# Optimization experiments

Measured on AMD Instinct MI355X. Metric: run time of the kernel, lower is better.

Reference implementation:

```python
import math
import jax, jax.numpy as jnp
from jax import lax
import numpy as np

D_MODEL = 1024
BATCH = 4
SEQ = 4096
DEPTH = 1
DEC_BATCH = 16
DEC_SEQ = 16
PAST_LEN = 2048

CHUNK = 64
GLA_HEADS = 4
GLA_DK = 128
GLA_DV = 256
GLA_RANK = 16
GLA_TAU = 16.0
SWA_HEADS = 16
SWA_KV_HEADS = 4
SWA_HD = 64
SWA_GROUP = SWA_HEADS // SWA_KV_HEADS
WINDOW = 128
WIN_CHUNKS = WINDOW // CHUNK
SWA_KEYS = (WIN_CHUNKS + 1) * CHUNK
N_BUCKETS = 32
MAX_DISTANCE = 128
D_FF = 2816
EPS = 1e-6

GLA_QK = GLA_HEADS * GLA_DK
GLA_V = GLA_HEADS * GLA_DV
SWA_Q = SWA_HEADS * SWA_HD
SWA_KV = SWA_KV_HEADS * SWA_HD
IN_SPLITS = (GLA_QK, GLA_QK, GLA_V, GLA_V, GLA_RANK, SWA_Q, SWA_KV, SWA_KV, D_MODEL, D_MODEL)
IN_WIDTH = 2 * GLA_QK + 2 * GLA_V + GLA_RANK + SWA_Q + 2 * SWA_KV + 2 * D_MODEL


def rms_norm(x, g):
    xf = x.astype(jnp.float32)
    y = xf * lax.rsqrt(jnp.mean(xf * xf, axis=-1, keepdims=True) + EPS)
    return (y * g.astype(jnp.float32)).astype(x.dtype)


def swiglu_ffn(x, w_up, w_down):
    a, b = jnp.split(x @ w_up, 2, axis=-1)
    return (jax.nn.silu(a) * b) @ w_down


def t5_bucket(rel):
    nb = N_BUCKETS // 2
    ret = jnp.where(rel > 0, nb, 0)
    n = jnp.abs(rel)
    max_exact = nb // 2
    nf = jnp.maximum(n, 1).astype(jnp.float32)
    large = max_exact + (jnp.log(nf / max_exact) / math.log(MAX_DISTANCE / max_exact)
                         * (nb - max_exact)).astype(jnp.int32)
    large = jnp.minimum(large, nb - 1)
    return ret + jnp.where(n < max_exact, n, large)


def rel_pos_bias(rel_bias, qpos, kpos):
    bucket = t5_bucket(kpos[None, :] - qpos[:, None])
    b = jnp.transpose(rel_bias[bucket], (2, 0, 1)).astype(jnp.float32)
    return b.reshape(SWA_KV_HEADS, SWA_GROUP, qpos.shape[0], kpos.shape[0])


def window_mask(qpos, kpos):
    qc = (qpos // CHUNK)[..., :, None]
    kc = (kpos // CHUNK)[..., None, :]
    return (kpos[..., None, :] >= 0) & (kc <= qc) & (kc >= qc - WIN_CHUNKS)


def sink_attention(q, k, v, bias, sinks, mask):
    qg = q.reshape(q.shape[:-2] + (SWA_KV_HEADS, SWA_GROUP, SWA_HD))
    s = jnp.einsum('...qkgd,...skd->...kgqs', qg, k).astype(jnp.float32) * (SWA_HD ** -0.5) + bias
    s = jnp.where(mask, s, -jnp.inf)
    sink = sinks.astype(jnp.float32).reshape(SWA_KV_HEADS, SWA_GROUP, 1, 1)
    m = jnp.maximum(jnp.max(s, axis=-1, keepdims=True), sink)
    p = jnp.exp(s - m)
    probs = p / (jnp.sum(p, axis=-1, keepdims=True) + jnp.exp(sink - m))
    out = jnp.einsum('...kgqs,...skd->...qkgd', probs.astype(v.dtype), v)
    return out.reshape(out.shape[:-3] + (SWA_Q,))


def gla_chunk(S, q, k, v, g):
    L = q.shape[1]
    b = jnp.cumsum(g, axis=1)
    inter = jnp.einsum('blhk,bhkv->blhv', q * jnp.exp(b), S)
    causal = jnp.tril(jnp.ones((L, L), dtype=bool))[None, :, :, None, None]
    diff = b[:, :, None] - b[:, None, :]
    decay = jnp.exp(jnp.where(causal, diff, -jnp.inf))
    A = jnp.einsum('bthk,bshk,btshk->btsh', q, k, decay)
    intra = jnp.einsum('btsh,bshv->bthv', A, v)
    b_last = b[:, -1]
    k_dec = k * jnp.exp(b_last[:, None] - b)
    S_new = jnp.exp(b_last)[..., None] * S + jnp.einsum('bshk,bshv->bhkv', k_dec, v)
    return S_new, inter + intra


def mixer_project(h, w_in, gla_w_alpha, gla_b_alpha, q_norm, k_norm):
    lead = h.shape[:-1]
    offs = np.cumsum(IN_SPLITS)[:-1].tolist()
    gq, gk, gv, gr, ga, sq, sk, sv, gate_a, gate_b = jnp.split(h @ w_in, offs, axis=-1)
    f32 = jnp.float32
    q = gq.astype(f32).reshape(lead + (GLA_HEADS, GLA_DK)) * (GLA_DK ** -0.5)
    k = gk.astype(f32).reshape(lead + (GLA_HEADS, GLA_DK))
    v = gv.astype(f32).reshape(lead + (GLA_HEADS, GLA_DV))
    la = (jax.nn.log_sigmoid((ga @ gla_w_alpha + gla_b_alpha).astype(f32)) / GLA_TAU)
    la = la.reshape(lead + (GLA_HEADS, GLA_DK))
    sq = rms_norm(sq.reshape(lead + (SWA_HEADS, SWA_HD)), q_norm)
    sk = rms_norm(sk.reshape(lead + (SWA_KV_HEADS, SWA_HD)), k_norm)
    sv = sv.reshape(lead + (SWA_KV_HEADS, SWA_HD))
    return q, k, v, la, gr, sq, sk, sv, gate_a, gate_b


def mixer_merge(o_gla, gr, o_swa, gate_a, gate_b, gla_head_norm, w_branch, w_out):
    lead = o_swa.shape[:-1]
    o = rms_norm(o_gla, gla_head_norm).reshape(lead + (GLA_V,))
    o = (o * jax.nn.silu(gr.astype(jnp.float32))).astype(o_swa.dtype)
    y_a = o @ w_branch[:GLA_V]
    y_b = o_swa @ w_branch[GLA_V:]
    m = jax.nn.sigmoid(gate_a) * y_a + jax.nn.sigmoid(gate_b) * y_b
    return m @ w_out


def setup_inputs(seed: int = 0) -> dict:
    key = jax.random.key(seed)
    ks = jax.random.split(key, 24)
    f32 = jnp.float32

    def nrm(k, shape, scale):
        return jax.random.normal(k, shape, f32) * scale

    n_cache = min(WINDOW, PAST_LEN)
    return {
        "x_prompt": nrm(ks[0], (BATCH, SEQ, D_MODEL), 1.0),
        "x_sample": nrm(ks[1], (DEC_BATCH, DEC_SEQ, D_MODEL), 1.0),
        "cache_swa_k": nrm(ks[2], (DEPTH, DEC_BATCH, n_cache, SWA_KV_HEADS, SWA_HD), 1.0),
        "cache_swa_v": nrm(ks[3], (DEPTH, DEC_BATCH, n_cache, SWA_KV_HEADS, SWA_HD), 1.0),
        "state_gla": nrm(ks[4], (DEPTH, DEC_BATCH, GLA_HEADS, GLA_DK, GLA_DV), 0.5),
        "ffn1_norm": 1.0 + nrm(ks[5], (DEPTH, D_MODEL), 0.02),
        "ffn1_w_up": nrm(ks[6], (DEPTH, D_MODEL, 2 * D_FF), D_MODEL ** -0.5),
        "ffn1_w_down": nrm(ks[7], (DEPTH, D_FF, D_MODEL), D_FF ** -0.5),
        "mix_norm": 1.0 + nrm(ks[8], (DEPTH, D_MODEL), 0.02),
        "w_in": nrm(ks[9], (DEPTH, D_MODEL, IN_WIDTH), D_MODEL ** -0.5),
        "gla_w_alpha": nrm(ks[10], (DEPTH, GLA_RANK, GLA_QK), GLA_RANK ** -0.5),
        "gla_b_alpha": nrm(ks[11], (DEPTH, GLA_QK), 0.1),
        "gla_head_norm": 1.0 + nrm(ks[12], (DEPTH, GLA_DV), 0.02),
        "q_norm": 1.0 + nrm(ks[13], (DEPTH, SWA_HD), 0.02),
        "k_norm": 1.0 + nrm(ks[14], (DEPTH, SWA_HD), 0.02),
        "attn_sinks": nrm(ks[15], (DEPTH, SWA_HEADS), 0.5),
        "rel_bias": nrm(ks[16], (N_BUCKETS, SWA_HEADS), 0.1),
        "w_branch": nrm(ks[17], (DEPTH, GLA_V + SWA_Q, D_MODEL), GLA_V ** -0.5),
        "w_out": nrm(ks[18], (DEPTH, D_MODEL, D_MODEL), D_MODEL ** -0.5),
        "ffn2_norm": 1.0 + nrm(ks[19], (DEPTH, D_MODEL), 0.02),
        "ffn2_w_up": nrm(ks[20], (DEPTH, D_MODEL, 2 * D_FF), D_MODEL ** -0.5),
        "ffn2_w_down": nrm(ks[21], (DEPTH, D_FF, D_MODEL), D_FF ** -0.5),
        "final_norm": 1.0 + nrm(ks[22], (DEPTH, D_MODEL), 0.02),
    }


def reference(x_prompt, x_sample, cache_swa_k, cache_swa_v, state_gla,
              ffn1_norm, ffn1_w_up, ffn1_w_down, mix_norm, w_in, gla_w_alpha, gla_b_alpha,
              gla_head_norm, q_norm, k_norm, attn_sinks, rel_bias, w_branch, w_out,
              ffn2_norm, ffn2_w_up, ffn2_w_down, final_norm):
    B, S, _ = x_prompt.shape
    NC = S // CHUNK
    DB, L, _ = x_sample.shape
    n_cache = cache_swa_k.shape[2]

    q_loc = jnp.arange(CHUNK)
    k_loc = jnp.arange(SWA_KEYS) - WIN_CHUNKS * CHUNK
    blk = jnp.arange(NC)[:, None] * CHUNK
    mask_p = window_mask(blk + q_loc[None], blk + k_loc[None])[None, :, None, None]
    bias_p = rel_pos_bias(rel_bias, q_loc, k_loc)
    qpos_s = PAST_LEN + jnp.arange(L)
    kpos_s = jnp.concatenate([PAST_LEN - n_cache + jnp.arange(n_cache), qpos_s])
    mask_s = window_mask(qpos_s, kpos_s)
    bias_s = rel_pos_bias(rel_bias, qpos_s, kpos_s)

    def to_chunks(t):
        return jnp.moveaxis(t.reshape((B, NC, CHUNK) + t.shape[2:]), 1, 0)

    def gla_body(state, inp):
        return gla_chunk(state, *inp)

    xp, xs = x_prompt, x_sample
    kp_l, vp_l, sp_l, ks_l, vs_l, ss_l = [], [], [], [], [], []
    for l in range(DEPTH):
        xp = xp + 0.5 * swiglu_ffn(rms_norm(xp, ffn1_norm[l]), ffn1_w_up[l], ffn1_w_down[l])
        xs = xs + 0.5 * swiglu_ffn(rms_norm(xs, ffn1_norm[l]), ffn1_w_up[l], ffn1_w_down[l])

        q, k, v, la, gr, sq, sk, sv, ga, gb = mixer_project(
            rms_norm(xp, mix_norm[l]), w_in[l], gla_w_alpha[l], gla_b_alpha[l], q_norm[l], k_norm[l])
        S0 = jnp.zeros((B, GLA_HEADS, GLA_DK, GLA_DV), jnp.float32)
        S_fin, o_ch = lax.scan(gla_body, S0, (to_chunks(q), to_chunks(k), to_chunks(v), to_chunks(la)))
        o_gla = jnp.moveaxis(o_ch, 0, 1).reshape(B, S, GLA_HEADS, GLA_DV)
        qb = sq.reshape(B, NC, CHUNK, SWA_HEADS, SWA_HD)
        pad = jnp.zeros((B, WIN_CHUNKS, CHUNK, SWA_KV_HEADS, SWA_HD), sk.dtype)
        kpad = jnp.concatenate([pad, sk.reshape(B, NC, CHUNK, SWA_KV_HEADS, SWA_HD)], axis=1)
        vpad = jnp.concatenate([pad, sv.reshape(B, NC, CHUNK, SWA_KV_HEADS, SWA_HD)], axis=1)
        kb = jnp.concatenate([kpad[:, i:i + NC] for i in range(WIN_CHUNKS + 1)], axis=2)
        vb = jnp.concatenate([vpad[:, i:i + NC] for i in range(WIN_CHUNKS + 1)], axis=2)
        o_swa = sink_attention(qb, kb, vb, bias_p, attn_sinks[l], mask_p).reshape(B, S, SWA_Q)
        xp = xp + mixer_merge(o_gla, gr, o_swa, ga, gb, gla_head_norm[l], w_branch[l], w_out[l])
        n_keep = min(WINDOW, S)
        kp_l.append(sk[:, S - n_keep:])
        vp_l.append(sv[:, S - n_keep:])
        sp_l.append(S_fin.astype(state_gla.dtype))

        q, k, v, la, gr, sq, sk, sv, ga, gb = mixer_project(
            rms_norm(xs, mix_norm[l]), w_in[l], gla_w_alpha[l], gla_b_alpha[l], q_norm[l], k_norm[l])
        S_new, o_gla = gla_chunk(state_gla[l].astype(jnp.float32), q, k, v, la)
        k_all = jnp.concatenate([cache_swa_k[l].astype(sk.dtype), sk], axis=1)
        v_all = jnp.concatenate([cache_swa_v[l].astype(sv.dtype), sv], axis=1)
        o_swa = sink_attention(sq, k_all, v_all, bias_s, attn_sinks[l], mask_s)
        xs = xs + mixer_merge(o_gla, gr, o_swa, ga, gb, gla_head_norm[l], w_branch[l], w_out[l])
        ks_l.append(sk)
        vs_l.append(sv)
        ss_l.append(S_new.astype(state_gla.dtype))

        xp = xp + 0.5 * swiglu_ffn(rms_norm(xp, ffn2_norm[l]), ffn2_w_up[l], ffn2_w_down[l])
        xs = xs + 0.5 * swiglu_ffn(rms_norm(xs, ffn2_norm[l]), ffn2_w_up[l], ffn2_w_down[l])
        xp = rms_norm(xp, final_norm[l])
        xs = rms_norm(xs, final_norm[l])

    y_prompt = xp
    y_sample = xs
    new_k_prompt = jnp.stack(kp_l)
    new_v_prompt = jnp.stack(vp_l)
    new_gla_prompt = jnp.stack(sp_l)
    new_k_sample = jnp.stack(ks_l)
    new_v_sample = jnp.stack(vs_l)
    new_gla_sample = jnp.stack(ss_l)
    return (y_prompt, y_sample, new_k_prompt, new_v_prompt, new_gla_prompt, new_k_sample, new_v_sample, new_gla_sample)
```

## Files before the change

### kernel.hip

```cpp
#include <hip/hip_runtime.h>
#include <cstdio>
#include <cstdint>

#define LAS __attribute__((address_space(3)))
typedef unsigned short bf16_t;
typedef short bf16x8 __attribute__((ext_vector_type(8)));
typedef short s16x4 __attribute__((ext_vector_type(4)));
typedef float f32x4 __attribute__((ext_vector_type(4)));
typedef float f32x16 __attribute__((ext_vector_type(16)));
typedef unsigned u32x4 __attribute__((ext_vector_type(4)));
typedef unsigned u32x2 __attribute__((ext_vector_type(2)));
typedef float f32x2_t __attribute__((ext_vector_type(2)));
typedef __bf16 bf16x2_t __attribute__((ext_vector_type(2)));

constexpr int D = 1024, SEQ = 4096, NBATCH = 4, MP = NBATCH * SEQ, DBATCH = 16, DSEQ = 16, MS = DBATCH * DSEQ, M = MP + MS;
constexpr int FF = 2816, NUP = 2 * FF, NIN_V = 27 * 256;
constexpr int NCACHE = 128;
constexpr float EPS = 1e-6f;
constexpr float LOG2E = 1.4426950408889634f;

constexpr size_t MiB = 1u << 20;
constexpr size_t WS_CTL = 0, CTL_ZERO_BYTES = 64 * 1024;
constexpr size_t SSQ_BYTES = (size_t)M * 16 * 4;
constexpr size_t WS_SSQ = 65536, SSQ_STRIDE = SSQ_BYTES;
// ... 203 lines not shown
    static_assert(BASE_BF16, "the residual stream is bf16");
    const void* base; const void* base_s; float* outf; bf16_t* outb; float* ssq; float scale;
    __device__ __forceinline__ void operator()(const Acc& acc, const Unit& u, int wr, int wc, int fr, int fq) const {
        const size_t off0 = (size_t)(u.pm * BM + wr * 64 + fr) * D + u.pn * BM + wc * 32 + 8 * fq;
        u32x4 bw[2][4][2];
#pragma unroll
        for (int ai = 0; ai < 2; ++ai)
#pragma unroll
            for (int m = 0; m < 4; ++m)
#pragma unroll
                for (int bj = 0; bj < 2; ++bj) bw[ai][m][bj] = *(const u32x4*)((const bf16_t*)base + off0 + (size_t)(ai * HALF + m * 16) * D + bj * HALF);
#pragma unroll
        for (int ai = 0; ai < 2; ++ai)
#pragma unroll
            for (int m = 0; m < 4; ++m) {
                const int row = u.pm * BM + ai * HALF + wr * 64 + m * 16 + fr; float s = 0.f;
#pragma unroll
                for (int bj = 0; bj < 2; ++bj) {
                    const size_t off = off0 + (size_t)(ai * HALF + m * 16) * D + bj * HALF;
                    f32x4 b0, b1; unpack8(bw[ai][m][bj], b0, b1);
                    const f32x4 v0 = b0 + acc[ai][bj][m][0] * scale, v1 = b1 + acc[ai][bj][m][1] * scale;
                    s += (v0[0] * v0[0] + v0[1] * v0[1]) + (v0[2] * v0[2] + v0[3] * v0[3]) + (v1[0] * v1[0] + v1[1] * v1[1]) + (v1[2] * v1[2] + v1[3] * v1[3]);
                    if (OUT_F32) { *(f32x4*)(outf + off) = v0; *(f32x4*)(outf + off + 4) = v1; }
                    if (OUT_BF16) *(u32x4*)(outb + off) = pack8(v0, v1);
                }
                s += __shfl_xor(s, 16); s += __shfl_xor(s, 32);
                if (fq == 0) ssq[(size_t)row * 16 + u.pn * 4 + wc] = s;
            }
    }
};
struct EpiIn {
    static constexpr bool AFTER_DRAIN = false, KEEP_PART0 = false;
    bf16_t *QK, *V, *G, *AB, *SKV; float* GA; const LAS float* rtab; const float *qn, *kn; float* out;
    __device__ __forceinline__ void operator()(const Acc& acc, const Unit& u, int wr, int wc, int fr, int fq) const {
        const int pn = u.pn, cpos = wc * 32 + 8 * fq;
        const LAS float* rt = rtab + u.idx * 256 + wr * 64 + fr;
        f32x4 gq[2][2];
        { const float* gn = pn < 16 ? qn : kn;
#pragma unroll
          for (int bj = 0; bj < 2; ++bj) { gq[bj][0] = *(const f32x4*)(gn + bj * 32 + 8 * fq); gq[bj][1] = *(const f32x4*)(gn + bj * 32 + 8 * fq + 4); } }
#pragma unroll
        for (int ai = 0; ai < 2; ++ai)
#pragma unroll
            for (int m = 0; m < 4; ++m) {
                const int row = u.pm * BM + ai * HALF + wr * 64 + m * 16 + fr; const float r = rt[ai * HALF + m * 16];
                f32x4 v[2][2];
#pragma unroll
                for (int bj = 0; bj < 2; ++bj)
#pragma unroll
                    for (int n = 0; n < 2; ++n) v[bj][n] = acc[ai][bj][m][n] * r;
                if (pn >= 18 && pn < 26) {
                    bf16_t* dst = G + (size_t)row * 2048 + (pn - 18) * 128 + cpos;
                    f32x4 r0, r1, s0, s1;
#pragma unroll
                    for (int e = 0; e < 4; ++e) {
                        const float ea0 = fast_exp(-v[0][0][e]), ea1 = fast_exp(-v[0][1][e]), eb0 = fast_exp(-v[1][0][e]), eb1 = fast_exp(-v[1][1][e]);
                        s0[e] = __builtin_amdgcn_rcpf(1.f + eb0); s1[e] = __builtin_amdgcn_rcpf(1.f + eb1);
                        r0[e] = (1.f + eb0) * __builtin_amdgcn_rcpf(1.f + ea0); r1[e] = (1.f + eb1) * __builtin_amdgcn_rcpf(1.f + ea1);
                    }
                    *(u32x4*)dst = pack8(r0, r1); *(u32x4*)(dst + 1024) = pack8(s0, s1);
                } else if (pn < 12 || pn == 17) {
                    bf16_t* dst; float sc = 1.f;
                    if (pn < 4) { dst = QK + (size_t)row * 1024 + pn * 256; if (pn < 2) sc = 0.08838834764831845f; }
                    else if (pn < 8) dst = V + (size_t)row * 1024 + (pn - 4) * 256;
                    else if (pn < 12) dst = AB + (size_t)row * 2048 + (pn - 8) * 256;
                    else dst = SKV + (size_t)row * 512 + 256;
#pragma unroll
                    for (int bj = 0; bj < 2; ++bj) *(u32x4*)(dst + bj * HALF + cpos) = pack8(v[bj][0] * sc, v[bj][1] * sc);
                    if (pn == 17) {
                        float* o = nullptr;
                        if (u.pm == 64) o = out + OUT_VS + (size_t)(row - MP) * 256;
                        else if ((u.pm & 15) == 15 && ai == 1) o = out + OUT_VP + (size_t)((row >> 12) * 128 + ((row & 4095) - 3968)) * 256;
                        if (o) {
#pragma unroll
                            for (int bj = 0; bj < 2; ++bj) { *(f32x4*)(o + bj * HALF + cpos) = v[bj][0]; *(f32x4*)(o + bj * HALF + cpos + 4) = v[bj][1]; }
                        }
                    }
                } else if (pn < 17) {
                    float s = 0.f;
#pragma unroll
                    for (int bj = 0; bj < 2; ++bj)
#pragma unroll
                        for (int n = 0; n < 2; ++n) s += (v[bj][n][0] * v[bj][n][0] + v[bj][n][1] * v[bj][n][1]) + (v[bj][n][2] * v[bj][n][2] + v[bj][n][3] * v[bj][n][3]);
                    s += __shfl_xor(s, 16); s += __shfl_xor(s, 32);
                    const float hr = __builtin_amdgcn_rsqf(s * (1.0f / 64.0f) + EPS);
                    const bool isq = pn < 16; const float sc = isq ? (0.125f * LOG2E) * hr : hr;
                    bf16_t* dst = isq ? AB + (size_t)row * 2048 + 1024 + ((pn - 12) * 4 + wc) * 64 : SKV + (size_t)row * 512 + wc * 64;
                    float* o = nullptr;
                    if (!isq) { if (u.pm == 64) o = out + OUT_KS + (size_t)(row - MP) * 256 + wc * 64;
                                else if ((u.pm & 15) == 15 && ai == 1) o = out + OUT_KP + (size_t)((row >> 12) * 128 + ((row & 4095) - 3968)) * 256 + wc * 64; }
#pragma unroll
                    for (int bj = 0; bj < 2; ++bj) {
                        const int ch = bj * 32 + 8 * fq;
                        const f32x4 w0 = v[bj][0] * sc * gq[bj][0], w1 = v[bj][1] * sc * gq[bj][1];
                        *(u32x4*)(dst + ch) = pack8(w0, w1);
                        if (o) { *(f32x4*)(o + ch) = w0; *(f32x4*)(o + ch + 4) = w1; }
                    }
                } else {
                    if (wc == 0 && fq < 2) { *(f32x4*)(GA + (size_t)row * 16 + 8 * fq) = v[0][0]; *(f32x4*)(GA + (size_t)row * 16 + 8 * fq + 4) = v[0][1]; }
                }
            }
    }
};
struct EpiMerge {
    static constexpr bool AFTER_DRAIN = false, KEEP_PART0 = true;
    bf16_t* G; bf16_t* Go; int omask;
    __device__ __forceinline__ void operator()(Acc& acc, const Unit& u, int wr, int wc, int fr, int fq) const {
        const size_t off0 = (size_t)(u.pm * BM + wr * 64 + fr) * 2048 + u.pn * BM + wc * 32 + 8 * fq + (u.part ? 1024 : 0);
        u32x4 gw[2][4][2];
#pragma unroll
        for (int ai = 0; ai < 2; ++ai)
#pragma unroll
            for (int m = 0; m < 4; ++m)
#pragma unroll
                for (int bj = 0; bj < 2; ++bj) gw[ai][m][bj] = *(const u32x4*)(G + off0 + (size_t)(ai * HALF + m * 16) * 2048 + bj * HALF);
#pragma unroll
        for (int ai = 0; ai < 2; ++ai)
#pragma unroll
            for (int m = 0; m < 4; ++m) {
                const int row = u.pm * BM + ai * HALF + wr * 64 + m * 16 + fr;
#pragma unroll
                for (int bj = 0; bj < 2; ++bj) {
                    f32x4 a0, a1; unpack8(gw[ai][m][bj], a0, a1);
                    if (u.part == 0) { acc[ai][bj][m][0] *= a0; acc[ai][bj][m][1] *= a1; }
                    else {
                        bf16_t* po = Go + (size_t)(row & omask) * 2048 + u.pn * BM + bj * HALF + wc * 32 + 8 * fq;
                        *(u32x4*)po = pack8(a0 * acc[ai][bj][m][0], a1 * acc[ai][bj][m][1]);
                    }
                }
            }
    }
};
struct EpiFinal {
    static constexpr bool AFTER_DRAIN = true, KEEP_PART0 = false;
    const bf16_t* base; float* out; const float* gain; float* slots; unsigned* cnt; float scale;
// ... 95 lines not shown
            asm volatile("s_waitcnt vmcnt(0)" ::: "memory");
        }
    }
    __syncthreads();
}

constexpr int NWAVES = 8, NTHREADS = 512;
constexpr int RING_BYTES = 131072;
constexpr int MISC_OFF = RING_BYTES + 320;
constexpr int LDS_BYTES = 147456;

struct Params {
    const float* in[23]; float* out; unsigned char* ws; int ph_lo, ph_hi;
};

__device__ __forceinline__ float wave_sum(float v) {
#pragma unroll
    for (int o = 1; o < 64; o <<= 1) v += __shfl_xor(v, o);
    return v;
}

__device__ __forceinline__ int vgroup_src(int kind, int g, int& cnt) {
    cnt = 32;
    if (kind == 0) return g * 32;
    if (kind == 1) { const int pn = g >> 3, tg = g & 7; return (tg >> 2) * FF + pn * 128 + (tg & 3) * 32; }
    const int tile = g >> 3, tg = g & 7;
    if (tile < 12) return g * 32;
    if (tile < 17) { const int bj = tg >> 2, wc = tg & 3; const int base = tile < 16 ? 3088 + (tile - 12) * 256 : 4112; return base + 64 * wc + 32 * bj; }
    if (tile == 17) return 4368 + tg * 32;
    if (tile < 26) return 4624 + (tg >> 2) * 1024 + (tile - 18) * 128 + (tg & 3) * 32;
    if (tg == 0) { cnt = 16; return 3072; }
    cnt = 0; return 0;
}
__device__ __forceinline__ void p0_transpose_item(const float* W, int K, int Norig, int kind, const float* gain, bf16_t* WT, LAS float* scr, int item, int ngroups, int lane) {
    const int kb = item / ngroups, g = item % ngroups, k0 = 64 * kb;
    int cnt; const int src = vgroup_src(kind, g, cnt);
    const int n = lane & 31;
    const int ks = lane >> 3, n4 = (lane & 7) * 4; const bool okc = n4 < cnt;
    const float* wp = W + (size_t)(k0 + ks) * Norig + src + (okc ? n4 : 0);
    f32x4 v[8];
#pragma unroll
    for (int i = 0; i < 8; ++i) v[i] = *(const f32x4*)(wp + (size_t)(8 * i) * Norig);
    const int c = lane & 7;
    f32x4 g0 = (f32x4){1.f, 1.f, 1.f, 1.f}, g1 = g0;
    if (gain) { g0 = *(const f32x4*)(gain + k0 + 8 * c); g1 = *(const f32x4*)(gain + k0 + 8 * c + 4); }
#pragma unroll
    for (int i = 0; i < 8; ++i) { LAS float* sp = scr + (8 * i + ks) * 33 + n4;
#pragma unroll
        for (int e = 0; e < 4; ++e) sp[e] = okc ? v[i][e] : 0.f; }
    LDS_WAIT(); asm volatile("" ::: "memory");
#pragma unroll
    for (int j = 0; j < 4; ++j) { const int nn = (lane >> 3) + 8 * j; const LAS float* sr = scr + (8 * c) * 33 + nn;
        u32x4 o; o.x = cvtpk(sr[0 * 33] * g0[0], sr[1 * 33] * g0[1]); o.y = cvtpk(sr[2 * 33] * g0[2], sr[3 * 33] * g0[3]); o.z = cvtpk(sr[4 * 33] * g1[0], sr[5 * 33] * g1[1]); o.w = cvtpk(sr[6 * 33] * g1[2], sr[7 * 33] * g1[3]);
        *(u32x4*)(WT + (size_t)(g * 32 + nn) * K + k0 + 8 * c) = o; }
    LDS_WAIT(); asm volatile("" ::: "memory");
}

namespace swa {
constexpr int KST = 72, VSS = 96;
constexpr int OFF_K = 0, OFF_V = 192 * KST * 2, OFF_TBL = OFF_V + 192 * VSS * 2, LDS_USED = OFF_TBL + 4 * 256 * 4;
typedef short v4i16_t __attribute__((ext_vector_type(4)));
__device__ __forceinline__ s16x4 tr16(const LAS bf16_t* p) { return __builtin_bit_cast(s16x4, __builtin_amdgcn_ds_read_tr16_b64_v4i16((LAS v4i16_t*)p)); }
__device__ __forceinline__ int t5_bucket(int rel) {
    const int n = rel < 0 ? -rel : rel; const int ret = rel > 0 ? 16 : 0;
    if (n < 8) return ret + n;
    int large = 8 + (int)(2.0f * __log2f((float)n * 0.125f) + 1e-4f); if (large > 15) large = 15;
    return ret + large;
}
struct Item { int b, kh, c, kvmin, kvmax; bool samp; };
__device__ __forceinline__ Item decode(int item) {
    Item t; t.samp = item >= 1024;
    if (!t.samp) { t.b = item >> 8; t.kh = (item >> 6) & 3; t.c = item & 63; } else { const int s = item - 1024; t.b = s >> 2; t.kh = s & 3; t.c = 0; }
    t.kvmin = t.samp ? 0 : (t.c >= 2 ? 0 : 128 - 64 * t.c); t.kvmax = t.samp ? 144 : 192; return t;
}
__device__ __forceinline__ void fetch(const Item& t, const bf16_t* SKV, const float* cache_k, const float* cache_v, u32x4 (&kw)[3], u32x4 (&vw)[3]) {
    const int tid = threadIdx.x, ch = tid & 7;
#pragma unroll
    for (int i = 0; i < 3; ++i) {
        const int kv = (tid >> 3) + 64 * i;
        kw[i] = (u32x4){0u, 0u, 0u, 0u}; vw[i] = kw[i];
        if (t.samp && i < 2) {
            const float* pk = cache_k + ((size_t)(t.b * 128 + kv) * 4 + t.kh) * 64 + ch * 8; const float* pv = cache_v + ((size_t)(t.b * 128 + kv) * 4 + t.kh) * 64 + ch * 8;
            const f32x4 k0 = *(const f32x4*)pk, k1 = *(const f32x4*)(pk + 4), v0 = *(const f32x4*)pv, v1 = *(const f32x4*)(pv + 4);
            kw[i] = pg8::pack8(k0, k1); vw[i] = pg8::pack8(v0, v1);
        } else {
            const int kvc = kv < t.kvmin ? t.kvmin : (kv >= t.kvmax ? t.kvmax - 1 : kv);
            const size_t row = t.samp ? (size_t)(MP + t.b * 16 + (kvc - 128)) : (size_t)(t.b * SEQ + 64 * (t.c - 2) + kvc);
            const bf16_t* p = SKV + row * 512 + t.kh * 64 + ch * 8;
// ... 437 lines not shown
        *(u32x2*)pt = pack4(m);
        return m;
    }
};
}

__global__ void __launch_bounds__(NTHREADS, 2) fwd_kernel(Params P) {
    extern __shared__ __attribute__((aligned(16))) unsigned char lds_raw[];
    LAS unsigned char* lds = (LAS unsigned char*)lds_raw;
    volatile LAS unsigned* MISC = (volatile LAS unsigned*)(lds + MISC_OFF);
    const int tid = threadIdx.x, lane = tid & 63; const int wave = __builtin_amdgcn_readfirstlane(tid >> 6);
    const int G = gridDim.x, bx = blockIdx.x;
    unsigned char* ws = P.ws; float* out = P.out; unsigned char* outb = (unsigned char*)P.out;
    for (int u = tid; u < (LDS_BYTES - RING_BYTES) / 4; u += NTHREADS) ((LAS unsigned*)(lds + RING_BYTES))[u] = 0u;
    __syncthreads();
    const bool use_bar = (P.ph_hi - P.ph_lo) > 1;
    XcdBarrier bar; bar.bar = (unsigned*)(ws + WS_CTL); bar.x = 0; bar.st = nullptr;
    if (use_bar) bar = xcd_barrier_post((unsigned*)(ws + WS_CTL), MISC + 8);
    const int lo = P.ph_lo, hi = P.ph_hi;
#ifndef PHASE_MASK
#define PHASE_MASK 0xFFF
#endif
#define IN(k) (((PHASE_MASK >> (k)) & 1) && lo <= (k) && (k) < hi)
#define SEAM(k) do { if (IN(k) && IN((k) + 1)) xcd_barrier(bar); } while (0)
    float* ssq0 = (float*)(ws + WS_SSQ); float* ssq1 = (float*)(ws + WS_SSQ + SSQ_STRIDE); float* ssq2 = (float*)(ws + WS_SSQ + 2 * SSQ_STRIDE); float* ssq3 = (float*)(ws + WS_SSQ + 3 * SSQ_STRIDE);
    float* GA = (float*)(ws + WS_GA); float* DV = (float*)(ws + WS_DV);
    bf16_t* XA = (bf16_t*)(ws + WS_XA); bf16_t* QK = (bf16_t*)(ws + WS_QK); bf16_t* Vb = (bf16_t*)(ws + WS_V); bf16_t* Gb = (bf16_t*)(ws + WS_G); bf16_t* AB = (bf16_t*)(ws + WS_AB);
    bf16_t* SKV = (bf16_t*)(ws + WS_SKV); bf16_t* Hb = (bf16_t*)(ws + WS_H); float* X2F = (float*)(ws + WS_AB);
    bf16_t* Wup1 = (bf16_t*)(outb + OW_UP1); bf16_t* Wdn1 = (bf16_t*)(outb + OW_DN1); bf16_t* Win = (bf16_t*)(outb + OW_IN); bf16_t* Wbr = (bf16_t*)(outb + OW_BR);
    bf16_t* Wout = (bf16_t*)(outb + OW_OUT); bf16_t* Wup2 = (bf16_t*)(outb + OW_UP2); bf16_t* Wdn2 = (bf16_t*)(ws + WS_WDN2);
    float* DS = (float*)(outb + O_DS);
    const int gw = bx * NWAVES + wave, NGW = G * NWAVES;

    constexpr int G_UP = NUP / 32, G_DN = D / 32, G_IN = NIN_V / 32, G_BR = D / 32;
    constexpr int I_UP = (D / 64) * G_UP, I_DN = (FF / 64) * G_DN, I_IN = (D / 64) * G_IN, I_BR = (2048 / 64) * G_BR, I_OUT = (D / 64) * G_BR;
#define CONVERT_LIST(LIST, first_, stride_) do { LAS float* scr_ = (LAS float*)(lds + wave * 16384); \
        const int n_ = (LIST) == 0 ? I_UP : (LIST) == 1 ? I_DN + I_IN + I_BR + I_OUT : (LIST) == 2 ? I_UP : I_DN; \
        for (int it_ = (first_); it_ < n_; it_ += (stride_)) { int r_ = it_; \
            if ((LIST) == 0) { p0_transpose_item(P.in[6], D, NUP, 1, P.in[5], Wup1, scr_, r_, G_UP, lane); } \
            else if ((LIST) == 2) { p0_transpose_item(P.in[20], D, NUP, 1, P.in[19], Wup2, scr_, r_, G_UP, lane); } \
            else if ((LIST) == 3) { p0_transpose_item(P.in[21], FF, D, 0, nullptr, Wdn2, scr_, r_, G_DN, lane); } \
            else { if (r_ < I_DN) { p0_transpose_item(P.in[7], FF, D, 0, nullptr, Wdn1, scr_, r_, G_DN, lane); continue; } r_ -= I_DN; \
                   if (r_ < I_IN) { p0_transpose_item(P.in[9], D, 6672, 2, P.in[8], Win, scr_, r_, G_IN, lane); continue; } r_ -= I_IN; \
                   if (r_ < I_BR) { p0_transpose_item(P.in[17], 2048, D, 0, nullptr, Wbr, scr_, r_, G_BR, lane); continue; } r_ -= I_BR; \
                   p0_transpose_item(P.in[18], D, D, 0, nullptr, Wout, scr_, r_, G_BR, lane); } } } while (0)
#define CONVERT_ON_LIGHT(LIST, nwg_) do { const int rem_ = (nwg_) % G; const int nl_ = rem_ ? G - rem_ : G, lc_ = rem_ ? bx - rem_ : bx; \
        if (lc_ >= 0) CONVERT_LIST(LIST, lc_ * NWAVES + wave, nl_ * NWAVES); } while (0)
    const bool split_conv = (lo == 0 && hi == 12);
    if (IN(0)) {
        CONVERT_LIST(0, gw, NGW);
        if (!split_conv) { CONVERT_LIST(1, gw, NGW); CONVERT_LIST(2, gw, NGW); CONVERT_LIST(3, gw, NGW); }
        {
            f32x4 v[2][4], vn[2][4];
            auto xrow = [&](int m) -> const f32x4* { const float* xr = (m < MP) ? P.in[0] + (size_t)m * D : P.in[1] + (size_t)(m - MP) * D; return (const f32x4*)xr + lane; };
            int m0 = 2 * gw;
            if (m0 < M) {
#pragma unroll
                for (int q = 0; q < 2; ++q) { const f32x4* xv = xrow(m0 + q);
#pragma unroll
                    for (int j = 0; j < 4; ++j) v[q][j] = xv[64 * j]; }
            }
            for (; m0 < M; m0 += 2 * NGW) {
                const int mn = m0 + 2 * NGW; const bool more = mn < M;
                if (more) {
#pragma unroll
                    for (int q = 0; q < 2; ++q) { const f32x4* xv = xrow(mn + q);
#pragma unroll
                        for (int j = 0; j < 4; ++j) vn[q][j] = xv[64 * j]; }
                }
                float sq[2];
#pragma unroll
                for (int q = 0; q < 2; ++q) { float s2 = 0.f;
#pragma unroll
                    for (int j = 0; j < 4; ++j) s2 += (v[q][j][0] * v[q][j][0] + v[q][j][1] * v[q][j][1]) + (v[q][j][2] * v[q][j][2] + v[q][j][3] * v[q][j][3]);
                    sq[q] = wave_sum(s2); }
#pragma unroll
                for (int q = 0; q < 2; ++q) { const int m = m0 + q; u32x2* o8 = (u32x2*)(XA + (size_t)m * D) + lane;
#pragma unroll
                    for (int j = 0; j < 4; ++j) o8[64 * j] = (u32x2){cvtpk(v[q][j][0], v[q][j][1]), cvtpk(v[q][j][2], v[q][j][3])};
                    if (lane == 0) ssq0[(size_t)m * 16] = __builtin_amdgcn_rsqf(sq[q] * (1.0f / D) + EPS); }
                if (more) {
#pragma unroll
                    for (int q = 0; q < 2; ++q)
#pragma unroll
                        for (int j = 0; j < 4; ++j) v[q][j] = vn[q][j];
                }
            }
        }
    }
    SEAM(0);
    LAS float* rtab = (LAS float*)(lds + RING_BYTES + 2048);
#define RSTD_TABLE_FILL(S_, ssq_, DIRECT_) do { \
        for (int ui_ = 0; ui_ < 8; ++ui_) { pg8::Unit u_; if (!(S_).next(ui_, u_)) break; \
            if (tid < 256) { const int row_ = u_.pm * 256 + tid; rtab[ui_ * 256 + tid] = (DIRECT_) ? (ssq_)[(size_t)row_ * 16] : row_rstd((ssq_), row_); } } \
        __syncthreads(); } while (0)
    if (IN(1)) {
        pg8::Gemm g{XA, Wup1, D, D, D, 0}; pg8::Sched S; S.init(M, NUP, G, bx, 0);
        RSTD_TABLE_FILL(S, ssq0, true);
        pg8::EpiSwiglu E{Hb, rtab};
        pg8::gemm_phase(lds, g, S, E);
        if (split_conv) CONVERT_ON_LIGHT(1, (M / 256) * (NUP / 256));
    }
    SEAM(1);
    const bool stagger = (G == 256);
    const bool sk_early = stagger && ((bx >> 3) & 1) == 0;
    const int sk_piece = stagger ? (((bx >> 3) & 15) * 16 + 2 * (bx & 7) + (bx >> 7)) : bx;
    if (IN(2)) {
        pg8::Gemm g{Hb, Wdn1, FF, FF, FF, 0}; pg8::Sched S; S.init(MP, D, G, bx, 0);
        pg8::EpiResidual<true, false, true> E{XA, nullptr, nullptr, XA, ssq1, 0.5f};
        skinny::EpiResidual<true, false, true> Es{XA, nullptr, XA, 0.5f};
        if (sk_early) skinny::phase<1, FF / 256, false>(lds, Hb, FF, Wdn1, FF, 0, ssq1, G, sk_piece, Es);
        pg8::gemm_phase(lds, g, S, E);
        if (!sk_early) skinny::phase<1, FF / 256, false>(lds, Hb, FF, Wdn1, FF, 0, ssq1, G, sk_piece, Es);
    }
    SEAM(2);
    if (IN(3)) {
        pg8::Gemm g{XA, Win, D, D, D, 0}; pg8::Sched S; S.init(M, NIN_V, G, bx, 0);
        RSTD_TABLE_FILL(S, ssq1, false);
        pg8::EpiIn E{QK, Vb, Gb, AB, SKV, GA, rtab, P.in[13], P.in[14], out};
        pg8::gemm_phase(lds, g, S, E);
        if (split_conv) CONVERT_ON_LIGHT(2, (M / 256) * (NIN_V / 256));
    }
    SEAM(3);
    if (IN(4)) {
#ifndef P4_SKIP_GLA
#ifndef P4_SKIP_GLA_A
#if defined(PROBE_GLAA)
// ... 120 lines not shown
```

Before: 1.042 ms.

## Software-pipeline weight conversion, hoist epilogue branches, batch rstd table loads

The weight transpose/convert loop becomes a three-stage software pipeline: global loads for the next two items are issued before the current item is transposed through LDS, so load latency overlaps the LDS work. The input-projection epilogue now branches on the column block once, outside the row loop, instead of once per row. The rstd table fill uses all threads and issues every row-norm load before computing, rather than running a serial per-unit loop. These trade extra registers for three live item buffers and more code against lower latency in the prologue phases.

Result: no change. 1.036 ms (-0.5%).

```diff
diff --git a/kernel.hip b/kernel.hip
--- a/kernel.hip
+++ b/kernel.hip
@@ -259,75 +259,72 @@
 struct EpiIn {
     static constexpr bool AFTER_DRAIN = false, KEEP_PART0 = false;
     bf16_t *QK, *V, *G, *AB, *SKV; float* GA; const LAS float* rtab; const float *qn, *kn; float* out;
+#define EPI_IN_ROWS(...) _Pragma("unroll") for (int ai = 0; ai < 2; ++ai) _Pragma("unroll") for (int m = 0; m < 4; ++m) { \
+            const int row = u.pm * BM + ai * HALF + wr * 64 + m * 16 + fr; const float r = rt[ai * HALF + m * 16]; f32x4 v[2][2]; \
+            _Pragma("unroll") for (int bj = 0; bj < 2; ++bj) _Pragma("unroll") for (int n = 0; n < 2; ++n) v[bj][n] = acc[ai][bj][m][n] * r; \
+            __VA_ARGS__ }
     __device__ __forceinline__ void operator()(const Acc& acc, const Unit& u, int wr, int wc, int fr, int fq) const {
         const int pn = u.pn, cpos = wc * 32 + 8 * fq;
         const LAS float* rt = rtab + u.idx * 256 + wr * 64 + fr;
-        f32x4 gq[2][2];
-        { const float* gn = pn < 16 ? qn : kn;
-#pragma unroll
-          for (int bj = 0; bj < 2; ++bj) { gq[bj][0] = *(const f32x4*)(gn + bj * 32 + 8 * fq); gq[bj][1] = *(const f32x4*)(gn + bj * 32 + 8 * fq + 4); } }
-#pragma unroll
-        for (int ai = 0; ai < 2; ++ai)
-#pragma unroll
-            for (int m = 0; m < 4; ++m) {
-                const int row = u.pm * BM + ai * HALF + wr * 64 + m * 16 + fr; const float r = rt[ai * HALF + m * 16];
-                f32x4 v[2][2];
-#pragma unroll
-                for (int bj = 0; bj < 2; ++bj)
-#pragma unroll
-                    for (int n = 0; n < 2; ++n) v[bj][n] = acc[ai][bj][m][n] * r;
-                if (pn >= 18 && pn < 26) {
-                    bf16_t* dst = G + (size_t)row * 2048 + (pn - 18) * 128 + cpos;
-                    f32x4 r0, r1, s0, s1;
-#pragma unroll
-                    for (int e = 0; e < 4; ++e) {
-                        const float ea0 = fast_exp(-v[0][0][e]), ea1 = fast_exp(-v[0][1][e]), eb0 = fast_exp(-v[1][0][e]), eb1 = fast_exp(-v[1][1][e]);
-                        s0[e] = __builtin_amdgcn_rcpf(1.f + eb0); s1[e] = __builtin_amdgcn_rcpf(1.f + eb1);
-                        r0[e] = (1.f + eb0) * __builtin_amdgcn_rcpf(1.f + ea0); r1[e] = (1.f + eb1) * __builtin_amdgcn_rcpf(1.f + ea1);
+        if (pn >= 18 && pn < 26) {
+            EPI_IN_ROWS({
+                bf16_t* dst = G + (size_t)row * 2048 + (pn - 18) * 128 + cpos;
+                f32x4 r0, r1, s0, s1;
+                _Pragma("unroll") for (int e = 0; e < 4; ++e) {
+                    const float ea0 = fast_exp(-v[0][0][e]), ea1 = fast_exp(-v[0][1][e]), eb0 = fast_exp(-v[1][0][e]), eb1 = fast_exp(-v[1][1][e]);
+                    s0[e] = __builtin_amdgcn_rcpf(1.f + eb0); s1[e] = __builtin_amdgcn_rcpf(1.f + eb1);
+                    r0[e] = (1.f + eb0) * __builtin_amdgcn_rcpf(1.f + ea0); r1[e] = (1.f + eb1) * __builtin_amdgcn_rcpf(1.f + ea1);
+                }
+                *(u32x4*)dst = pack8(r0, r1); *(u32x4*)(dst + 1024) = pack8(s0, s1);
+            })
+        } else if (pn < 12 || pn == 17) {
+            bf16_t* dst0; size_t ld; float sc = 1.f;
+            if (pn < 4) { dst0 = QK + pn * 256; ld = 1024; if (pn < 2) sc = 0.08838834764831845f; }
+            else if (pn < 8) { dst0 = V + (pn - 4) * 256; ld = 1024; }
+            else if (pn < 12) { dst0 = AB + (pn - 8) * 256; ld = 2048; }
+            else { dst0 = SKV + 256; ld = 512; }
+            EPI_IN_ROWS({
+                bf16_t* dst = dst0 + (size_t)row * ld;
+                _Pragma("unroll") for (int bj = 0; bj < 2; ++bj) *(u32x4*)(dst + bj * HALF + cpos) = pack8(v[bj][0] * sc, v[bj][1] * sc);
+                if (pn == 17) {
+                    float* o = nullptr;
+                    if (u.pm == 64) o = out + OUT_VS + (size_t)(row - MP) * 256;
+                    else if ((u.pm & 15) == 15 && ai == 1) o = out + OUT_VP + (size_t)((row >> 12) * 128 + ((row & 4095) - 3968)) * 256;
+                    if (o) {
+                        _Pragma("unroll") for (int bj = 0; bj < 2; ++bj) { *(f32x4*)(o + bj * HALF + cpos) = v[bj][0]; *(f32x4*)(o + bj * HALF + cpos + 4) = v[bj][1]; }
                     }
-                    *(u32x4*)dst = pack8(r0, r1); *(u32x4*)(dst + 1024) = pack8(s0, s1);
-                } else if (pn < 12 || pn == 17) {
-                    bf16_t* dst; float sc = 1.f;
-                    if (pn < 4) { dst = QK + (size_t)row * 1024 + pn * 256; if (pn < 2) sc = 0.08838834764831845f; }
-                    else if (pn < 8) dst = V + (size_t)row * 1024 + (pn - 4) * 256;
-                    else if (pn < 12) dst = AB + (size_t)row * 2048 + (pn - 8) * 256;
-                    else dst = SKV + (size_t)row * 512 + 256;
-#pragma unroll
-                    for (int bj = 0; bj < 2; ++bj) *(u32x4*)(dst + bj * HALF + cpos) = pack8(v[bj][0] * sc, v[bj][1] * sc);
-                    if (pn == 17) {
-                        float* o = nullptr;
-                        if (u.pm == 64) o = out + OUT_VS + (size_t)(row - MP) * 256;
-                        else if ((u.pm & 15) == 15 && ai == 1) o = out + OUT_VP + (size_t)((row >> 12) * 128 + ((row & 4095) - 3968)) * 256;
-                        if (o) {
-#pragma unroll
-                            for (int bj = 0; bj < 2; ++bj) { *(f32x4*)(o + bj * HALF + cpos) = v[bj][0]; *(f32x4*)(o + bj * HALF + cpos + 4) = v[bj][1]; }
-                        }
-                    }
-                } else if (pn < 17) {
-                    float s = 0.f;
-#pragma unroll
-                    for (int bj = 0; bj < 2; ++bj)
-#pragma unroll
-                        for (int n = 0; n < 2; ++n) s += (v[bj][n][0] * v[bj][n][0] + v[bj][n][1] * v[bj][n][1]) + (v[bj][n][2] * v[bj][n][2] + v[bj][n][3] * v[bj][n][3]);
-                    s += __shfl_xor(s, 16); s += __shfl_xor(s, 32);
-                    const float hr = __builtin_amdgcn_rsqf(s * (1.0f / 64.0f) + EPS);
-                    const bool isq = pn < 16; const float sc = isq ? (0.125f * LOG2E) * hr : hr;
-                    bf16_t* dst = isq ? AB + (size_t)row * 2048 + 1024 + ((pn - 12) * 4 + wc) * 64 : SKV + (size_t)row * 512 + wc * 64;
-                    float* o = nullptr;
-                    if (!isq) { if (u.pm == 64) o = out + OUT_KS + (size_t)(row - MP) * 256 + wc * 64;
-                                else if ((u.pm & 15) == 15 && ai == 1) o = out + OUT_KP + (size_t)((row >> 12) * 128 + ((row & 4095) - 3968)) * 256 + wc * 64; }
-#pragma unroll
-                    for (int bj = 0; bj < 2; ++bj) {
-                        const int ch = bj * 32 + 8 * fq;
-                        const f32x4 w0 = v[bj][0] * sc * gq[bj][0], w1 = v[bj][1] * sc * gq[bj][1];
-                        *(u32x4*)(dst + ch) = pack8(w0, w1);
-                        if (o) { *(f32x4*)(o + ch) = w0; *(f32x4*)(o + ch + 4) = w1; }
-                    }
-                } else {
-                    if (wc == 0 && fq < 2) { *(f32x4*)(GA + (size_t)row * 16 + 8 * fq) = v[0][0]; *(f32x4*)(GA + (size_t)row * 16 + 8 * fq + 4) = v[0][1]; }
-                }
-            }
-    }
+                }
+            })
+        } else if (pn < 17) {
+            f32x4 gq[2][2];
+            { const float* gn = pn < 16 ? qn : kn;
+              _Pragma("unroll") for (int bj = 0; bj < 2; ++bj) { gq[bj][0] = *(const f32x4*)(gn + bj * 32 + 8 * fq); gq[bj][1] = *(const f32x4*)(gn + bj * 32 + 8 * fq + 4); } }
+            const bool isq = pn < 16;
+            EPI_IN_ROWS({
+                float s = 0.f;
+                _Pragma("unroll") for (int bj = 0; bj < 2; ++bj)
+                    _Pragma("unroll") for (int n = 0; n < 2; ++n) s += (v[bj][n][0] * v[bj][n][0] + v[bj][n][1] * v[bj][n][1]) + (v[bj][n][2] * v[bj][n][2] + v[bj][n][3] * v[bj][n][3]);
+                s += __shfl_xor(s, 16); s += __shfl_xor(s, 32);
+                const float hr = __builtin_amdgcn_rsqf(s * (1.0f / 64.0f) + EPS);
+                const float sc = isq ? (0.125f * LOG2E) * hr : hr;
+                bf16_t* dst = isq ? AB + (size_t)row * 2048 + 1024 + ((pn - 12) * 4 + wc) * 64 : SKV + (size_t)row * 512 + wc * 64;
+                float* o = nullptr;
+                if (!isq) { if (u.pm == 64) o = out + OUT_KS + (size_t)(row - MP) * 256 + wc * 64;
+                            else if ((u.pm & 15) == 15 && ai == 1) o = out + OUT_KP + (size_t)((row >> 12) * 128 + ((row & 4095) - 3968)) * 256 + wc * 64; }
+                _Pragma("unroll") for (int bj = 0; bj < 2; ++bj) {
+                    const int ch = bj * 32 + 8 * fq;
+                    const f32x4 w0 = v[bj][0] * sc * gq[bj][0], w1 = v[bj][1] * sc * gq[bj][1];
+                    *(u32x4*)(dst + ch) = pack8(w0, w1);
+                    if (o) { *(f32x4*)(o + ch) = w0; *(f32x4*)(o + ch + 4) = w1; }
+                }
+            })
+        } else {
+            EPI_IN_ROWS({
+                if (wc == 0 && fq < 2) { *(f32x4*)(GA + (size_t)row * 16 + 8 * fq) = v[0][0]; *(f32x4*)(GA + (size_t)row * 16 + 8 * fq + 4) = v[0][1]; }
+            })
+        }
+    }
+#undef EPI_IN_ROWS
 };
 struct EpiMerge {
     static constexpr bool AFTER_DRAIN = false, KEEP_PART0 = true;
@@ -489,28 +486,62 @@
     if (tg == 0) { cnt = 16; return 3072; }
     cnt = 0; return 0;
 }
-__device__ __forceinline__ void p0_transpose_item(const float* W, int K, int Norig, int kind, const float* gain, bf16_t* WT, LAS float* scr, int item, int ngroups, int lane) {
-    const int kb = item / ngroups, g = item % ngroups, k0 = 64 * kb;
-    int cnt; const int src = vgroup_src(kind, g, cnt);
-    const int n = lane & 31;
-    const int ks = lane >> 3, n4 = (lane & 7) * 4; const bool okc = n4 < cnt;
-    const float* wp = W + (size_t)(k0 + ks) * Norig + src + (okc ? n4 : 0);
-    f32x4 v[8];
-#pragma unroll
-    for (int i = 0; i < 8; ++i) v[i] = *(const f32x4*)(wp + (size_t)(8 * i) * Norig);
-    const int c = lane & 7;
-    f32x4 g0 = (f32x4){1.f, 1.f, 1.f, 1.f}, g1 = g0;
-    if (gain) { g0 = *(const f32x4*)(gain + k0 + 8 * c); g1 = *(const f32x4*)(gain + k0 + 8 * c + 4); }
+struct ConvSet { f32x4 v[8]; f32x4 g0, g1; };
+struct ConvJob { const float* W; const float* gain; bf16_t* WT; int K, Norig, kind, kb, g; };
+constexpr int G_UP = NUP / 32, G_DN = D / 32, G_IN = NIN_V / 32, G_BR = D / 32;
+constexpr int I_UP = (D / 64) * G_UP, I_DN = (FF / 64) * G_DN, I_IN = (D / 64) * G_IN, I_BR = (2048 / 64) * G_BR, I_OUT = (D / 64) * G_BR;
+template <int LIST> __host__ __device__ constexpr int conv_count() { return LIST == 0 ? I_UP : LIST == 1 ? I_DN + I_IN + I_BR + I_OUT : LIST == 2 ? I_UP : I_DN; }
+template <int LIST> __device__ __forceinline__ ConvJob conv_job(int r, const Params& P) {
+    unsigned char* outb = (unsigned char*)P.out; ConvJob j;
+#define CJ_SET(W_, K_, N_, kind_, gain_, WT_, NG_) do { j.W = (W_); j.K = (K_); j.Norig = (N_); j.kind = (kind_); j.gain = (gain_); j.WT = (bf16_t*)(WT_); j.kb = r / (NG_); j.g = r % (NG_); } while (0)
+    if (LIST == 0) CJ_SET(P.in[6], D, NUP, 1, P.in[5], outb + OW_UP1, G_UP);
+    else if (LIST == 2) CJ_SET(P.in[20], D, NUP, 1, P.in[19], outb + OW_UP2, G_UP);
+    else if (LIST == 3) CJ_SET(P.in[21], FF, D, 0, nullptr, P.ws + WS_WDN2, G_DN);
+    else if (r < I_DN) CJ_SET(P.in[7], FF, D, 0, nullptr, outb + OW_DN1, G_DN);
+    else if ((r -= I_DN) < I_IN) CJ_SET(P.in[9], D, 6672, 2, P.in[8], outb + OW_IN, G_IN);
+    else if ((r -= I_IN) < I_BR) CJ_SET(P.in[17], 2048, D, 0, nullptr, outb + OW_BR, G_BR);
+    else { r -= I_BR; CJ_SET(P.in[18], D, D, 0, nullptr, outb + OW_OUT, G_BR); }
+#undef CJ_SET
+    return j;
+}
+__device__ __forceinline__ void conv_fetch(const ConvJob& j, int lane, ConvSet& s) {
+    const int k0 = 64 * j.kb; int cnt; const int src = vgroup_src(j.kind, j.g, cnt);
+    const int ks = lane >> 3, n4 = (lane & 7) * 4, c = lane & 7; const bool okc = n4 < cnt;
+    const float* gp = j.gain ? j.gain + k0 + 8 * c : j.W;
+    s.g0 = *(const f32x4*)gp; s.g1 = *(const f32x4*)(gp + 4);
+    const float* wp = j.W + (size_t)(k0 + ks) * j.Norig + src + (okc ? n4 : 0);
+#pragma unroll
+    for (int i = 0; i < 8; ++i) s.v[i] = *(const f32x4*)(wp + (size_t)(8 * i) * j.Norig);
+}
+__device__ __forceinline__ void conv_emit(const ConvJob& j, int lane, const ConvSet& s, LAS float* scr) {
+    const int k0 = 64 * j.kb; int cnt; (void)vgroup_src(j.kind, j.g, cnt);
+    const int ks = lane >> 3, n4 = (lane & 7) * 4, c = lane & 7; const bool okc = n4 < cnt;
+    const f32x4 one = (f32x4){1.f, 1.f, 1.f, 1.f}; const f32x4 g0 = j.gain ? s.g0 : one, g1 = j.gain ? s.g1 : one;
 #pragma unroll
     for (int i = 0; i < 8; ++i) { LAS float* sp = scr + (8 * i + ks) * 33 + n4;
 #pragma unroll
-        for (int e = 0; e < 4; ++e) sp[e] = okc ? v[i][e] : 0.f; }
+        for (int e = 0; e < 4; ++e) sp[e] = okc ? s.v[i][e] : 0.f; }
     LDS_WAIT(); asm volatile("" ::: "memory");
 #pragma unroll
-    for (int j = 0; j < 4; ++j) { const int nn = (lane >> 3) + 8 * j; const LAS float* sr = scr + (8 * c) * 33 + nn;
+    for (int q = 0; q < 4; ++q) { const int nn = (lane >> 3) + 8 * q; const LAS float* sr = scr + (8 * c) * 33 + nn;
         u32x4 o; o.x = cvtpk(sr[0 * 33] * g0[0], sr[1 * 33] * g0[1]); o.y = cvtpk(sr[2 * 33] * g0[2], sr[3 * 33] * g0[3]); o.z = cvtpk(sr[4 * 33] * g1[0], sr[5 * 33] * g1[1]); o.w = cvtpk(sr[6 * 33] * g1[2], sr[7 * 33] * g1[3]);
-        *(u32x4*)(WT + (size_t)(g * 32 + nn) * K + k0 + 8 * c) = o; }
+        *(u32x4*)(j.WT + (size_t)(j.g * 32 + nn) * j.K + k0 + 8 * c) = o; }
     LDS_WAIT(); asm volatile("" ::: "memory");
+}
+#define CONV_LANDED(s_) do { asm volatile("" :: "v"((s_).v[0]), "v"((s_).v[1]), "v"((s_).v[2]), "v"((s_).v[3]), "v"((s_).v[4]), "v"((s_).v[5]), "v"((s_).v[6]), "v"((s_).v[7]), "v"((s_).g0), "v"((s_).g1)); } while (0)
+template <int LIST> __device__ __forceinline__ void convert_list(int first, int stride, const Params& P, LAS float* scr, int lane) {
+    constexpr int n = conv_count<LIST>();
+    if (first >= n) return;
+    ConvSet A, B, C;
+#define CONV_JOB(it_) conv_job<LIST>((it_) < n ? (it_) : n - 1, P)
+    conv_fetch(CONV_JOB(first), lane, A); conv_fetch(CONV_JOB(first + stride), lane, B);
+    CONV_LANDED(A); CONV_LANDED(B);
+    for (int it = first; it < n; it += 3 * stride) {
+        conv_fetch(CONV_JOB(it + 2 * stride), lane, C); conv_emit(CONV_JOB(it), lane, A, scr);
+        conv_fetch(CONV_JOB(it + 3 * stride), lane, A); if (it + stride < n) conv_emit(CONV_JOB(it + stride), lane, B, scr);
+        conv_fetch(CONV_JOB(it + 4 * stride), lane, B); if (it + 2 * stride < n) conv_emit(CONV_JOB(it + 2 * stride), lane, C, scr);
+    }
+#undef CONV_JOB
 }
 
 namespace swa {
@@ -1014,18 +1045,7 @@
     float* DS = (float*)(outb + O_DS);
     const int gw = bx * NWAVES + wave, NGW = G * NWAVES;
 
-    constexpr int G_UP = NUP / 32, G_DN = D / 32, G_IN = NIN_V / 32, G_BR = D / 32;
-    constexpr int I_UP = (D / 64) * G_UP, I_DN = (FF / 64) * G_DN, I_IN = (D / 64) * G_IN, I_BR = (2048 / 64) * G_BR, I_OUT = (D / 64) * G_BR;
-#define CONVERT_LIST(LIST, first_, stride_) do { LAS float* scr_ = (LAS float*)(lds + wave * 16384); \
-        const int n_ = (LIST) == 0 ? I_UP : (LIST) == 1 ? I_DN + I_IN + I_BR + I_OUT : (LIST) == 2 ? I_UP : I_DN; \
-        for (int it_ = (first_); it_ < n_; it_ += (stride_)) { int r_ = it_; \
-            if ((LIST) == 0) { p0_transpose_item(P.in[6], D, NUP, 1, P.in[5], Wup1, scr_, r_, G_UP, lane); } \
-            else if ((LIST) == 2) { p0_transpose_item(P.in[20], D, NUP, 1, P.in[19], Wup2, scr_, r_, G_UP, lane); } \
-            else if ((LIST) == 3) { p0_transpose_item(P.in[21], FF, D, 0, nullptr, Wdn2, scr_, r_, G_DN, lane); } \
-            else { if (r_ < I_DN) { p0_transpose_item(P.in[7], FF, D, 0, nullptr, Wdn1, scr_, r_, G_DN, lane); continue; } r_ -= I_DN; \
-                   if (r_ < I_IN) { p0_transpose_item(P.in[9], D, 6672, 2, P.in[8], Win, scr_, r_, G_IN, lane); continue; } r_ -= I_IN; \
-                   if (r_ < I_BR) { p0_transpose_item(P.in[17], 2048, D, 0, nullptr, Wbr, scr_, r_, G_BR, lane); continue; } r_ -= I_BR; \
-                   p0_transpose_item(P.in[18], D, D, 0, nullptr, Wout, scr_, r_, G_BR, lane); } } } while (0)
+#define CONVERT_LIST(LIST, first_, stride_) convert_list<LIST>((first_), (stride_), P, (LAS float*)(lds + wave * 16384), lane)
 #define CONVERT_ON_LIGHT(LIST, nwg_) do { const int rem_ = (nwg_) % G; const int nl_ = rem_ ? G - rem_ : G, lc_ = rem_ ? bx - rem_ : bx; \
         if (lc_ >= 0) CONVERT_LIST(LIST, lc_ * NWAVES + wave, nl_ * NWAVES); } while (0)
     const bool split_conv = (lo == 0 && hi == 12);
@@ -1073,8 +1093,15 @@
     SEAM(0);
     LAS float* rtab = (LAS float*)(lds + RING_BYTES + 2048);
 #define RSTD_TABLE_FILL(S_, ssq_, DIRECT_) do { \
-        for (int ui_ = 0; ui_ < 8; ++ui_) { pg8::Unit u_; if (!(S_).next(ui_, u_)) break; \
-            if (tid < 256) { const int row_ = u_.pm * 256 + tid; rtab[ui_ * 256 + tid] = (DIRECT_) ? (ssq_)[(size_t)row_ * 16] : row_rstd((ssq_), row_); } } \
+        const int rr_ = tid & 255, uh_ = tid >> 8; f32x4 tv_[4][4]; bool ok_[4];     \
+        _Pragma("unroll") for (int j_ = 0; j_ < 4; ++j_) { pg8::Unit u_; ok_[j_] = (S_).next(2 * j_ + uh_, u_); const float* p_ = (ssq_) + (size_t)((ok_[j_] ? u_.pm : 0) * 256 + rr_) * 16; \
+            _Pragma("unroll") for (int q_ = 0; q_ < ((DIRECT_) ? 1 : 4); ++q_) tv_[j_][q_] = *(const f32x4*)(p_ + 4 * q_); } \
+        _Pragma("unroll") for (int j_ = 0; j_ < 4; ++j_) { float r_; \
+            if (DIRECT_) r_ = tv_[j_][0][0]; \
+            else { const f32x4 a_ = tv_[j_][0], b_ = tv_[j_][1], c_ = tv_[j_][2], d_ = tv_[j_][3]; \
+                   const float s_ = ((a_[0] + a_[1]) + (a_[2] + a_[3])) + ((b_[0] + b_[1]) + (b_[2] + b_[3])) + ((c_[0] + c_[1]) + (c_[2] + c_[3])) + ((d_[0] + d_[1]) + (d_[2] + d_[3])); \
+                   r_ = __builtin_amdgcn_rsqf(s_ * (1.0f / D) + EPS); } \
+            if (ok_[j_]) rtab[(2 * j_ + uh_) * 256 + rr_] = r_; } \
         __syncthreads(); } while (0)
     if (IN(1)) {
         pg8::Gemm g{XA, Wup1, D, D, D, 0}; pg8::Sched S; S.init(M, NUP, G, bx, 0);
```
